# Kernel tuning notes

Hardware: AMD Instinct MI355X
Metric: run time of the kernel (lower is better)

Reference implementation:

```python
"""One layer of a hybrid decoder trunk with parallel head groups (Hymba-style).

x: (BATCH, SEQ, D_MODEL) float32 -> returns (BATCH, SEQ, D_MODEL).
Layer:
  h   = RMSNorm_pre(x)
  [q_a|k_a|v_a|q_b|k_b|v_b] = h @ W_in          (one combined projection)
  y_a = sliding-window GQA with learned sinks + ALiBi (8 q heads, 2 kv heads, window 128)
  y_b = differential attention + ALiBi (4 heads, dual 64-d q/k, 128-d v, learned lambda)
  x   = x + RMSNorm_post(concat(y_a, y_b) @ W_out)
  x   = x + RMSNorm_post(W_down(gelu(g) * v)), [g|v] = causal_dwconv3(RMSNorm_pre(x) @ W_up)
"""
import math
import jax, jax.numpy as jnp
from jax import lax
import numpy as np

D_MODEL = 1024
BATCH = 4
SEQ = 8192
DEPTH = 1

HEAD_DIM = 64
SWA_Q_HEADS = 8
SWA_KV_HEADS = 2
SWA_GROUP = SWA_Q_HEADS // SWA_KV_HEADS
WINDOW = 128
DIFF_HEADS = 4
DIFF_V_DIM = 2 * HEAD_DIM
SWA_WIDTH = SWA_Q_HEADS * HEAD_DIM
DIFF_WIDTH = DIFF_HEADS * DIFF_V_DIM
MIX_WIDTH = SWA_WIDTH + DIFF_WIDTH
QA_COLS = SWA_Q_HEADS * HEAD_DIM
KA_COLS = SWA_KV_HEADS * HEAD_DIM
VA_COLS = SWA_KV_HEADS * HEAD_DIM
QB_COLS = DIFF_HEADS * 2 * HEAD_DIM
KB_COLS = DIFF_HEADS * 2 * HEAD_DIM
VB_COLS = DIFF_HEADS * DIFF_V_DIM
IN_COLS = QA_COLS + KA_COLS + VA_COLS + QB_COLS + KB_COLS + VB_COLS
IN_SPLITS = (QA_COLS, QA_COLS + KA_COLS, QA_COLS + KA_COLS + VA_COLS,
             QA_COLS + KA_COLS + VA_COLS + QB_COLS,
             QA_COLS + KA_COLS + VA_COLS + QB_COLS + KB_COLS)
Q_BLOCK = 128
D_FF = 4 * D_MODEL
CONV_WIDTH = 3
EPS = 1e-6


def rms_norm(x, g):
    xf = x.astype(jnp.float32)
    xf = xf * lax.rsqrt(jnp.mean(xf * xf, axis=-1, keepdims=True) + EPS)
    return (xf * g.astype(jnp.float32)).astype(x.dtype)


def alibi_slopes(n):
    """Standard ALiBi geometric slopes for n heads, sorted steepest first."""
    def pow2(m):
        start = 2.0 ** (-8.0 / m)
        return [start ** (i + 1) for i in range(m)]
    if math.log2(n).is_integer():
        s = pow2(n)
    else:
        c = 2 ** int(math.floor(math.log2(n)))
        s = pow2(c) + pow2(2 * c)[0::2][: n - c]
    return np.array(sorted(s, reverse=True), dtype=np.float32)


def swa_sink_attention(q, k, v, sinks, slopes):
    """q: (B,S,Hq,dh); k,v: (B,S,Hkv,dh); sinks, slopes: (Hq,). Returns (B,S,Hq*dh)."""
    B, S = q.shape[0], q.shape[1]
    nb = S // WINDOW
    qb = q.reshape(B, nb, WINDOW, SWA_KV_HEADS, SWA_GROUP, HEAD_DIM)
    kb = k.reshape(B, nb, WINDOW, SWA_KV_HEADS, HEAD_DIM)
    vb = v.reshape(B, nb, WINDOW, SWA_KV_HEADS, HEAD_DIM)
    pad = ((0, 0), (1, 0), (0, 0), (0, 0), (0, 0))
    kk = jnp.concatenate([jnp.pad(kb, pad)[:, :-1], kb], axis=2)
    vv = jnp.concatenate([jnp.pad(vb, pad)[:, :-1], vb], axis=2)
    scores = jnp.einsum("bnqhgd,bnkhd->bnhgqk", qb, kk).astype(jnp.float32)
    scores = scores * (HEAD_DIM ** -0.5)
    qpos = jnp.arange(WINDOW)[:, None] + WINDOW
    kpos = jnp.arange(2 * WINDOW)[None, :]
    dist = qpos - kpos
    valid = (dist >= 0) & (dist < WINDOW)
    abs_k = jnp.arange(nb)[:, None, None] * WINDOW + kpos[None] - WINDOW
    valid = valid[None] & (abs_k >= 0)
    sl = slopes.reshape(SWA_KV_HEADS, SWA_GROUP)[:, :, None, None]
    scores = scores - sl * dist.astype(jnp.float32)[None, None]
    scores = jnp.where(valid[None, :, None, None], scores, -jnp.inf)
    sink = jnp.broadcast_to(
        sinks.astype(jnp.float32).reshape(1, 1, SWA_KV_HEADS, SWA_GROUP, 1, 1),
        scores.shape[:-1] + (1,))
    p = jax.nn.softmax(jnp.concatenate([scores, sink], axis=-1), axis=-1)[..., :-1]
    out = jnp.einsum("bnhgqk,bnkhd->bnqhgd", p.astype(v.dtype), vv)
    return out.reshape(B, S, SWA_Q_HEADS * HEAD_DIM)


def diff_attention(q, k, v, lam, slopes, subln_g, lambda_init):
    """q,k: (B,S,H,2,dh); v: (B,S,H,2dh); lam scalar; slopes (H,). Returns (B,S,H*2dh)."""
    B, S = q.shape[0], q.shape[1]
    nb = S // Q_BLOCK
    qb = q.reshape(B, nb, Q_BLOCK, DIFF_HEADS, 2, HEAD_DIM).transpose(1, 0, 2, 3, 4, 5)
    kpos = jnp.arange(S)

    def block(args):
        q_blk, i = args
        s = jnp.einsum("bqhmd,bkhmd->bhmqk", q_blk, k).astype(jnp.float32)
        s = s * (HEAD_DIM ** -0.5)
        dist = (i * Q_BLOCK + jnp.arange(Q_BLOCK))[:, None] - kpos[None, :]
        s = s - slopes[None, :, None, None, None] * dist.astype(jnp.float32)
        s = jnp.where(dist >= 0, s, -jnp.inf)
        p = jax.nn.softmax(s, axis=-1)
        p_diff = p[:, :, 0] - lam * p[:, :, 1]
        return jnp.einsum("bhqk,bkhe->bqhe", p_diff.astype(v.dtype), v)

    out = lax.map(block, (qb, jnp.arange(nb)))
    out = out.transpose(1, 0, 2, 3, 4).reshape(B, S, DIFF_HEADS, DIFF_V_DIM)
    out = rms_norm(out, subln_g) * (1.0 - lambda_init)
    return out.reshape(B, S, DIFF_HEADS * DIFF_V_DIM)


def conv_ffn(h, w_up, conv_w, conv_b, w_down):
    u = jnp.einsum("bsd,df->bsf", h, w_up)
    up = jnp.pad(u, ((0, 0), (CONV_WIDTH - 1, 0), (0, 0)))
    S = u.shape[1]
    c = (conv_w[0] * up[:, 0:S] + conv_w[1] * up[:, 1:S + 1]
         + conv_w[2] * up[:, 2:S + 2] + conv_b)
    g, val = jnp.split(c, 2, axis=-1)
    return jnp.einsum("bsf,fd->bsd", jax.nn.gelu(g, approximate=True) * val, w_down)


def setup_inputs(seed: int = 0) -> dict:
    key = jax.random.key(seed)
    ks = jax.random.split(key, 18)
    f32 = jnp.float32

    def nrm(k, shape, scale):
        return jax.random.normal(k, shape, f32) * scale

    def gain(k, shape):
        return 1.0 + 0.05 * jax.random.normal(k, shape, f32)

    return {
        "x": nrm(ks[0], (BATCH, SEQ, D_MODEL), 1.0),
        "attn_pre_g": gain(ks[1], (DEPTH, D_MODEL)),
        "w_in": nrm(ks[2], (DEPTH, D_MODEL, IN_COLS), D_MODEL ** -0.5),
        "swa_sinks": nrm(ks[3], (DEPTH, SWA_Q_HEADS), 0.5),
        "swa_out_g": gain(ks[4], (DEPTH, SWA_WIDTH)),
        "diff_lq1": nrm(ks[5], (DEPTH, HEAD_DIM), 0.1),
        "diff_lk1": nrm(ks[6], (DEPTH, HEAD_DIM), 0.1),
        "diff_lq2": nrm(ks[7], (DEPTH, HEAD_DIM), 0.1),
        "diff_lk2": nrm(ks[8], (DEPTH, HEAD_DIM), 0.1),
        "diff_subln_g": gain(ks[9], (DEPTH, DIFF_V_DIM)),
        "w_out": nrm(ks[10], (DEPTH, MIX_WIDTH, D_MODEL), MIX_WIDTH ** -0.5),
        "attn_post_g": gain(ks[11], (DEPTH, D_MODEL)),
        "ffn_pre_g": gain(ks[12], (DEPTH, D_MODEL)),
        "w_up": nrm(ks[13], (DEPTH, D_MODEL, 2 * D_FF), D_MODEL ** -0.5),
        "conv_w": nrm(ks[14], (DEPTH, CONV_WIDTH, 2 * D_FF), CONV_WIDTH ** -0.5),
        "conv_b": nrm(ks[15], (DEPTH, 2 * D_FF), 0.02),
        "w_down": nrm(ks[16], (DEPTH, D_FF, D_MODEL), D_FF ** -0.5),
        "ffn_post_g": gain(ks[17], (DEPTH, D_MODEL)),
    }


def reference(x, attn_pre_g, w_in, swa_sinks, swa_out_g, diff_lq1, diff_lk1, diff_lq2,
              diff_lk2, diff_subln_g, w_out, attn_post_g, ffn_pre_g, w_up, conv_w, conv_b,
              w_down, ffn_post_g):
    B, S = x.shape[0], x.shape[1]
    slopes = jnp.asarray(alibi_slopes(SWA_Q_HEADS + DIFF_HEADS))
    swa_slopes = slopes[:SWA_Q_HEADS]
    diff_slopes = slopes[SWA_Q_HEADS:]
    for layer in range(DEPTH):
        lambda_init = 0.8 - 0.6 * math.exp(-0.3 * layer)
        h = rms_norm(x, attn_pre_g[layer])
        proj = jnp.einsum("bsd,de->bse", h, w_in[layer])
        q_a, k_a, v_a, q_b, k_b, v_b = jnp.split(proj, IN_SPLITS, axis=-1)
        y_a = swa_sink_attention(
            q_a.reshape(B, S, SWA_Q_HEADS, HEAD_DIM),
            k_a.reshape(B, S, SWA_KV_HEADS, HEAD_DIM),
            v_a.reshape(B, S, SWA_KV_HEADS, HEAD_DIM),
            swa_sinks[layer], swa_slopes)
        y_a = rms_norm(y_a, swa_out_g[layer])
        lam = (jnp.exp(jnp.sum(diff_lq1[layer].astype(jnp.float32) * diff_lk1[layer].astype(jnp.float32)))
               - jnp.exp(jnp.sum(diff_lq2[layer].astype(jnp.float32) * diff_lk2[layer].astype(jnp.float32)))
               + lambda_init)
        y_b = diff_attention(
            q_b.reshape(B, S, DIFF_HEADS, 2, HEAD_DIM),
            k_b.reshape(B, S, DIFF_HEADS, 2, HEAD_DIM),
            v_b.reshape(B, S, DIFF_HEADS, DIFF_V_DIM),
            lam, diff_slopes, diff_subln_g[layer], lambda_init)
        mix = jnp.concatenate([y_a, y_b], axis=-1)
        x = x + rms_norm(jnp.einsum("bse,ed->bsd", mix, w_out[layer]), attn_post_g[layer])
        h2 = rms_norm(x, ffn_pre_g[layer])
        f = conv_ffn(h2, w_up[layer], conv_w[layer], conv_b[layer], w_down[layer])
        x = x + rms_norm(f, ffn_post_g[layer])
    return x
```

## Files before the change

### kernel.hip

```cpp
#include <hip/hip_runtime.h>
#include <hip/hip_cooperative_groups.h>
#include <hip/hip_bf16.h>
#include <cstdio>
#include <cstdint>
namespace cg = cooperative_groups;

namespace pg8 {
#define PG8_LAS __attribute__((address_space(3)))
typedef unsigned short bf16_t;
typedef short bf16x8 __attribute__((ext_vector_type(8)));
typedef float f32x4 __attribute__((ext_vector_type(4)));
typedef unsigned u32x4 __attribute__((ext_vector_type(4)));
constexpr int BM = 256, BK = 64, HALF = 128, HTB = HALF * BK * 2  , STAGE_BYTES = 8 * HTB, NXCD = 8, WGM = 8;

__host__ __device__ __forceinline__ int lds_byte(int r, int c) { const int st = (r >> 4) * 2 + (c >> 5), rr = r & 15, cc = c & 31, ob = rr * 64 + cc * 2; return st * 1024 + (ob ^ (((ob >> 9) & 1) << 5)); }
__host__ __device__ __forceinline__ void stage_rc(int b, int& R, int& C) { const int st = b / 1024, sb = b % 1024, swz = sb ^ (((sb >> 9) & 1) << 5); R = (st >> 1) * 16 + swz / 64; C = (st & 1) * 32 + (swz % 64) / 2; }
__host__ __device__ __forceinline__ int perm32(int rho) { const int n = rho >> 4, i = rho & 15; return 8 * (i >> 2) + 4 * n + (i & 3); }

struct Unit { int pm, pn; };
struct Gemm { const bf16_t* A; const bf16_t* Bt; int M, N, K; };

struct StaticOrder {
    int nM, nN, nwg, G, c;
    __host__ __device__ void init(int M, int N, int G_, int c_) { nM = M / BM; nN = N / BM; nwg = nM * nN; G = G_; c = c_; }
// ... 268 lines not shown
    float a = MX3(p0[0], p0[1], p1[0]), b = MX3(p0[2], p0[3], p1[1]); a = MX3(a, p1[2], p1[3]);
#pragma unroll
    for (int r = 4; r < 16; r += 4) { a = MX3(a, p0[r], p0[r + 1]); b = MX3(b, p0[r + 2], p0[r + 3]); a = MX3(a, p1[r], p1[r + 1]); b = MX3(b, p1[r + 2], p1[r + 3]); }
    return half_swap_max(__builtin_fmaxf(a, b)); }
#define WAIT_BAR(N) asm volatile("s_waitcnt vmcnt(" #N ") lgkmcnt(0)\n\ts_barrier" ::: "memory")
#define PKF(P, i) cvtpk(P[i], P[i + 1])

constexpr int DK_SLOT = 8192, DV_SLOT = 16384, D_LDS_K = 0, D_LDS_V = 3 * DK_SLOT;
template <int THRL>
__device__ __forceinline__ void diff_pass(int b, int h, int m, int qb, const bf16* QB, const bf16* KB, const bf16* VB, char* shm, f32x16 (&o)[4], float& l_out) {
    int tid_ = threadIdx.x; asm volatile("" : "+v"(tid_));
    const int tid = tid_, lane = tid & 63, r32 = lane & 31, hi = lane >> 5; const int wid = __builtin_amdgcn_readfirstlane(tid >> 6);
    const long rowbase = (long)b * SEQ; const int q0 = qb * 256;
    const bf16* Qw = QB + (rowbase + q0 + wid * 32) * 512 + h * 128 + m * 64;
    const char* Kt = (const char*)KB + ((size_t)((b * 4 + h) * 2 + m) * 128) * 8192 + wid * 1024 + lane * 16;
    const char* Vt = (const char*)VB + ((size_t)(b * 4 + h) * 128) * 16384 + wid * 1024 + lane * 16;
    const unsigned lds0 = (unsigned)(uintptr_t)shm;
    const unsigned kdst = lds0 + D_LDS_K + wid * 1024, vdst = lds0 + D_LDS_V + wid * 1024;
#define DMA_T(t, s) do { glds16(Kt + (size_t)(t) * 8192, (unsigned)__builtin_amdgcn_readfirstlane(kdst + (s) * DK_SLOT)); \
        glds16(Vt + (size_t)(t) * 16384, (unsigned)__builtin_amdgcn_readfirstlane(vdst + (s) * DV_SLOT)); \
        glds16(Vt + (size_t)(t) * 16384 + 8192, (unsigned)__builtin_amdgcn_readfirstlane(vdst + (s) * DV_SLOT + 8192)); } while (0)
    const lds_cptr shm3 = (lds_cptr)shm;
    const lds_cptr kp0 = shm3 + D_LDS_K + hi * 1024 + r32 * 16;
    const lds_cptr vp0 = shm3 + D_LDS_V + ((lane >> 4) & 1) * 32 + (lane & 3) * 8 + (4 * hi + ((lane & 15) >> 2)) * 64;
    const int NT = 4 * (qb + 1);
    DMA_T(0, 0); DMA_T(1, 1);
    bf16x8 qr[4];
#pragma unroll
    for (int d0 = 0; d0 < 4; ++d0) qr[d0] = *reinterpret_cast<const bf16x8*>(&Qw[(long)r32 * 512 + d0 * 16 + hi * 8]);
    const float beta = LOG2E * __builtin_amdgcn_exp2f(-(float)(5 + h));
    const float B64 = 64.f * beta, W32 = __builtin_amdgcn_exp2f(32.f * beta), Whi = hi ? __builtin_amdgcn_exp2f(4.f * beta) : 1.f;
    float Wr[16];
#pragma unroll
    for (int r = 0; r < 16; ++r) Wr[r] = __uint_as_float(__builtin_amdgcn_readfirstlane(__float_as_uint(__builtin_amdgcn_exp2f(beta * (float)((r & 3) + 8 * (r >> 2))))));
#pragma unroll
    for (int d = 0; d < 4; ++d) o[d] = f32x16{};
    float nm = 0.f, l_reg = 0.f;
    const int qrel = wid * 32 + r32;
    int slot = 0, slot2 = 2;
#pragma unroll 1
    for (int t = 0; t < NT; ++t) {
        if (t + 1 < NT) WAIT_BAR(3); else WAIT_BAR(0);
        if (t + 2 < NT) DMA_T(t + 2, slot2);
        f32x16 ci;
#pragma unroll
        for (int r = 0; r < 16; ++r) ci[r] = nm;
        f32x16 p0, p1;
        const lds_cptr kp = kp0 + slot * DK_SLOT;
        p0 = MFMA32(kfrag(kp), qr[0], ci); p1 = MFMA32(kfrag(kp + 512), qr[0], ci);
#pragma unroll
        for (int d0 = 1; d0 < 4; ++d0) { p0 = MFMA32(kfrag(kp + d0 * 2048), qr[d0], p0); p1 = MFMA32(kfrag(kp + d0 * 2048 + 512), qr[d0], p1); }
        const int jb = t - (NT - 4);
        if (jb >= 0) {
            const int kb = 64 * jb + 4 * hi;
#pragma unroll
            for (int r = 0; r < 16; ++r) { const int kv = kb + (r & 3) + 8 * (r >> 2); if (kv > qrel) p0[r] = -INFINITY; if (kv + 32 > qrel) p1[r] = -INFINITY; }
        }
        const float rm = rowmax2(p0, p1);
        const float dl = (t == 0) ? rm : ((rm > (float)THRL) ? rm : 0.f);
        const float f = (t == 0) ? 1.f : __builtin_amdgcn_exp2f(-dl);
        nm -= dl; l_reg *= f;
#pragma unroll
        for (int r = 0; r < 16; ++r) { p0[r] -= dl; p1[r] -= dl; }
        if (__any(f != 1.f)) {
#pragma unroll
            for (int d = 0; d < 4; ++d)
#pragma unroll
                for (int r = 0; r < 16; ++r) o[d][r] *= f;
        }
        float s0 = 0.f, s1 = 0.f;
#pragma unroll
        for (int r = 0; r < 16; ++r) { p0[r] = __builtin_amdgcn_exp2f(p0[r]); p1[r] = __builtin_amdgcn_exp2f(p1[r]); s0 = __builtin_fmaf(p0[r], Wr[r], s0); s1 = __builtin_fmaf(p1[r], Wr[r], s1); }
        l_reg += Whi * (s0 + W32 * s1);
        u32x4 pw[4];
        pw[0] = (u32x4){PKF(p0, 0), PKF(p0, 2), PKF(p0, 4), PKF(p0, 6)}; pw[1] = (u32x4){PKF(p0, 8), PKF(p0, 10), PKF(p0, 12), PKF(p0, 14)};
        pw[2] = (u32x4){PKF(p1, 0), PKF(p1, 2), PKF(p1, 4), PKF(p1, 6)}; pw[3] = (u32x4){PKF(p1, 8), PKF(p1, 10), PKF(p1, 12), PKF(p1, 14)};
        const lds_cptr vp = vp0 + slot * DV_SLOT;
#pragma unroll
        for (int d0 = 0; d0 < 4; ++d0) {
#pragma unroll
            for (int ks = 0; ks < 4; ++ks) {
                const s16x4 lo = vtr(vp + d0 * 4096 + ks * 1024), hv = vtr(vp + d0 * 4096 + ks * 1024 + 512);
                const bf16x8 vf = (bf16x8){lo[0], lo[1], lo[2], lo[3], hv[0], hv[1], hv[2], hv[3]};
                o[d0] = MFMA32(vf, __builtin_bit_cast(bf16x8, pw[ks]), o[d0]);
            }
            __builtin_amdgcn_sched_barrier(0);
        }
        nm += B64;
        slot = (slot == 2) ? 0 : slot + 1; slot2 = (slot2 == 2) ? 0 : slot2 + 1;
    }
    l_out = half_swap_sum(l_reg);
    WAIT_BAR(0);
#undef DMA_T
}

__device__ __forceinline__ void diff_unit(int b, int h, int qb, const bf16* QB, const bf16* KB, const bf16* VB, bf16* MIX, float* stash, float lam, const float* subg, char* shm) {
    int tid_ = threadIdx.x; asm volatile("" : "+v"(tid_));
    const int tid = tid_, lane = tid & 63, r32 = lane & 31, hi = lane >> 5; const int wid = __builtin_amdgcn_readfirstlane(tid >> 6);
    f32x16 o[4]; float l;
#pragma unroll 1
    for (int m = 0; m < 2; ++m) {
        diff_pass<6>(b, h, m, qb, QB, KB, VB, shm, o, l);
        if (m == 0) {
            const float rl = __builtin_amdgcn_rcpf(l);
            f32x4* st = (f32x4*)stash + tid * 16;
#pragma unroll
            for (int d = 0; d < 4; ++d)
#pragma unroll
                for (int g = 0; g < 4; ++g) st[d * 4 + g] = (f32x4){o[d][4 * g] * rl, o[d][4 * g + 1] * rl, o[d][4 * g + 2] * rl, o[d][4 * g + 3] * rl};
        } else {
            const float rl = lam * __builtin_amdgcn_rcpf(l);
            const f32x4* st = (const f32x4*)stash + tid * 16; float ss = 0.f;
#pragma unroll
            for (int d = 0; d < 4; ++d)
#pragma unroll
                for (int g = 0; g < 4; ++g) { const f32x4 a = st[d * 4 + g];
#pragma unroll
                    for (int e = 0; e < 4; ++e) { const float v = a[e] - o[d][4 * g + e] * rl; o[d][4 * g + e] = v; ss = __builtin_fmaf(v, v, ss); } }
            ss = half_swap_sum(ss);
            const float rs = 0.8f * __builtin_amdgcn_rsqf(ss * (1.0f / 128.0f) + 1e-6f);
            bf16* orow = MIX + ((long)b * SEQ + qb * 256 + wid * 32 + r32) * 1024 + 512 + h * 128 + 4 * hi;
#pragma unroll
            for (int d = 0; d < 4; ++d)
#pragma unroll
                for (int g = 0; g < 4; ++g) { const f32x4 gg = *(const f32x4*)(subg + 32 * d + 8 * g + 4 * hi);
                    u32x2 w; w.x = cvtpk(o[d][4 * g] * rs * gg[0], o[d][4 * g + 1] * rs * gg[1]); w.y = cvtpk(o[d][4 * g + 2] * rs * gg[2], o[d][4 * g + 3] * rs * gg[3]);
                    *(u32x2*)(orow + 32 * d + 8 * g) = w; }
        }
    }
}

__device__ __forceinline__ void swa_unit(int b, int nb, const bf16* QA, const bf16* KA, const bf16* VA, bf16* MIX, const float* sinks, const float* gain, char* shm, int ss_off) {
    int tid_ = threadIdx.x; asm volatile("" : "+v"(tid_));
    const int tid = tid_, lane = tid & 63, r32 = lane & 31, hi = lane >> 5; const int wid = __builtin_amdgcn_readfirstlane(tid >> 6);
    const long t0 = (long)b * SEQ + nb * 128;
    LAS char* sh = (LAS char*)shm;
#pragma unroll 4
    for (int i = 0; i < 16; ++i) {
        const int p = i * 512 + tid, kvh = p >> 12, rem = p & 4095, isV = rem >> 11, r2 = rem & 2047, key = r2 >> 3, c = r2 & 7;
        const bool valid = (nb > 0) || key >= 128;
        const bf16* src = (isV ? VA : KA) + (t0 - 128 + key) * 128 + kvh * 64 + c * 8;
        u32x4 v = (u32x4){0u, 0u, 0u, 0u}; if (valid) v = *(const u32x4*)src;
        const int dst = isV ? (65536 + kvh * 32768 + (c >> 2) * 16384 + (key >> 4) * 1024 + (key & 15) * 64 + (c & 3) * 16) : (kvh * 32768 + c * 4096 + key * 16);
        *(LAS u32x4*)(sh + dst) = v;
    }
    __syncthreads();
    const int hq = wid, kvh = wid >> 2;
    const float slope2 = LOG2E * __builtin_amdgcn_exp2f(-0.5f * (float)(hq + 1)), sink2 = sinks[hq] * LOG2E;
    const lds_cptr Kf = (lds_cptr)shm + kvh * 32768 + hi * 4096 + r32 * 16;
    const lds_cptr Vf = (lds_cptr)shm + 65536 + kvh * 32768 + ((lane >> 4) & 1) * 32 + (lane & 3) * 8 + (4 * hi + ((lane & 15) >> 2)) * 64;
    LAS float* SS = (LAS float*)(sh + ss_off);
    for (int i = 0; i < 4; ++i) {
        const bf16* Qw = QA + (t0 + 32 * i + r32) * 512 + hq * 64 + hi * 8;
        bf16x8 qr[4];
#pragma unroll
        for (int d0 = 0; d0 < 4; ++d0) qr[d0] = *reinterpret_cast<const bf16x8*>(Qw + d0 * 16);
        f32x16 s[5];
#pragma unroll
        for (int c5 = 0; c5 < 5; ++c5) {
            const int ch = i + c5; const lds_cptr kp = Kf + ch * 512;
            f32x16 a = f32x16{};
#pragma unroll
            for (int d0 = 0; d0 < 4; ++d0) a = MFMA32(kfrag(kp + d0 * 8192), qr[d0], a);
            const int base = 128 + 32 * i + r32 - 32 * ch - 4 * hi;
#pragma unroll
            for (int r = 0; r < 16; ++r) { const int dist = base - ((r & 3) + 8 * (r >> 2)); const int fk = 32 * ch + 4 * hi + (r & 3) + 8 * (r >> 2);
                const bool ok = dist >= 0 && dist < 128 && (nb > 0 || fk >= 128);
                a[r] = ok ? a[r] - slope2 * (float)dist : -INFINITY; }
            s[c5] = a;
        }
        float mx = sink2;
#pragma unroll
        for (int c5 = 0; c5 < 5; ++c5)
#pragma unroll
            for (int r = 0; r < 16; r += 2) mx = MX3(mx, s[c5][r], s[c5][r + 1]);
        mx = half_swap_max(mx);
        float ls = 0.f;
#pragma unroll
        for (int c5 = 0; c5 < 5; ++c5)
#pragma unroll
            for (int r = 0; r < 16; ++r) { s[c5][r] = __builtin_amdgcn_exp2f(s[c5][r] - mx); ls += s[c5][r]; }
        ls = half_swap_sum(ls) + __builtin_amdgcn_exp2f(sink2 - mx);
        f32x16 o[2]; o[0] = f32x16{}; o[1] = f32x16{};
#pragma unroll
        for (int c5 = 0; c5 < 5; ++c5)
#pragma unroll
            for (int k2 = 0; k2 < 2; ++k2) {
                const u32x4 pw = (u32x4){PKF(s[c5], 8 * k2), PKF(s[c5], 8 * k2 + 2), PKF(s[c5], 8 * k2 + 4), PKF(s[c5], 8 * k2 + 6)};
                const int kg = 2 * (i + c5) + k2;
#pragma unroll
                for (int d0 = 0; d0 < 2; ++d0) {
                    const s16x4 lo = vtr(Vf + d0 * 16384 + kg * 1024), hv = vtr(Vf + d0 * 16384 + kg * 1024 + 512);
                    const bf16x8 vf = (bf16x8){lo[0], lo[1], lo[2], lo[3], hv[0], hv[1], hv[2], hv[3]};
                    o[d0] = MFMA32(vf, __builtin_bit_cast(bf16x8, pw), o[d0]);
                }
            }
        const float rl = __builtin_amdgcn_rcpf(ls); float ss = 0.f;
        bf16* orow = MIX + (t0 + 32 * i + r32) * 1024 + hq * 64 + 4 * hi;
#pragma unroll
        for (int d0 = 0; d0 < 2; ++d0)
#pragma unroll
            for (int g = 0; g < 4; ++g) {
                const float y0 = o[d0][4 * g] * rl, y1 = o[d0][4 * g + 1] * rl, y2 = o[d0][4 * g + 2] * rl, y3 = o[d0][4 * g + 3] * rl;
                ss += (y0 * y0 + y1 * y1) + (y2 * y2 + y3 * y3);
                u32x2 w; w.x = cvtpk(y0, y1); w.y = cvtpk(y2, y3); *(u32x2*)(orow + 32 * d0 + 8 * g) = w; }
        ss = half_swap_sum(ss);
        if (hi == 0) SS[(32 * i + r32) * 8 + hq] = ss;
    }
    __syncthreads();
#pragma unroll 4
    for (int i = 0; i < 16; ++i) {
        const int idx = i * 512 + tid, row = idx >> 6, chn = idx & 63;
        const f32x4 sa = *(const LAS f32x4*)(SS + row * 8), sb = *(const LAS f32x4*)(SS + row * 8 + 4);
        const float tot = (sa[0] + sa[1]) + (sa[2] + sa[3]) + (sb[0] + sb[1]) + (sb[2] + sb[3]);
        const float rr = __builtin_amdgcn_rsqf(tot * (1.0f / 512.0f) + 1e-6f);
        u32x4* pp = (u32x4*)(MIX + (t0 + row) * 1024 + chn * 8); const u32x4 v = *pp;
        const f32x4 g0 = *(const f32x4*)(gain + chn * 8), g1 = *(const f32x4*)(gain + chn * 8 + 4);
        u32x4 w;
        w.x = cvtpk(__uint_as_float(v.x << 16) * rr * g0[0], __uint_as_float(v.x & 0xffff0000u) * rr * g0[1]);
        w.y = cvtpk(__uint_as_float(v.y << 16) * rr * g0[2], __uint_as_float(v.y & 0xffff0000u) * rr * g0[3]);
        w.z = cvtpk(__uint_as_float(v.z << 16) * rr * g1[0], __uint_as_float(v.z & 0xffff0000u) * rr * g1[1]);
        w.w = cvtpk(__uint_as_float(v.w << 16) * rr * g1[2], __uint_as_float(v.w & 0xffff0000u) * rr * g1[3]);
        *pp = w;
    }
    __syncthreads();
}
#undef WAIT_BAR
#undef PKF
#undef MX3
#undef MFMA32
}

constexpr int NWAVES = 8;
constexpr int BATCH = 4, SEQ = 8192, DM = 1024, MTOK = BATCH * SEQ;
constexpr int NPROJ = 2304, DFF = 4096, NUP = 2 * DFF;
constexpr float EPS = 1e-6f, LOG2E_F = 1.4426950408889634f, QSCALE = 0.125f * 1.4426950408889634f;
constexpr size_t MiB = 1u << 20;
constexpr size_t WS_CTL = 0, WS_WIN = 1 * MiB, WS_WOUT = 6 * MiB, WS_WUP = 8 * MiB, WS_WDN = 24 * MiB, WS_XN = 32 * MiB;
constexpr size_t WS_QA = 96 * MiB, WS_KA = 128 * MiB, WS_VA = 136 * MiB, WS_QB = 144 * MiB, WS_KB = 176 * MiB, WS_VB = 208 * MiB, WS_MIX = 240 * MiB, WS_STASH = 304 * MiB;
constexpr size_t WS_ORAW = 96 * MiB, WS_ACT = 96 * MiB, WS_UB = 352 * MiB, WS_FRAW = 384 * MiB, WS_END = 448 * MiB;
constexpr int RING_BYTES = 131072, SS_OFF = RING_BYTES, LDS_BYTES = 147456;

#define GAS __attribute__((address_space(1)))
typedef unsigned short bf16;
typedef unsigned v4u __attribute__((ext_vector_type(4)));
typedef unsigned v2u __attribute__((ext_vector_type(2)));
typedef float f32x4 __attribute__((ext_vector_type(4)));
#define LDS_WAIT() asm volatile("s_waitcnt lgkmcnt(0)" ::: "memory")
__device__ __forceinline__ unsigned f2bf(float f) { unsigned u = __builtin_bit_cast(unsigned, f); return (u + 0x7fffu + ((u >> 16) & 1u)) >> 16; }
__device__ __forceinline__ unsigned pk2(float lo, float hi) { return f2bf(lo) | (f2bf(hi) << 16); }
__device__ __forceinline__ float bflo(unsigned w) { return __uint_as_float(w << 16); }
__device__ __forceinline__ float bfhi(unsigned w) { return __uint_as_float(w & 0xffff0000u); }
__device__ __forceinline__ float wave_sum(float v) {
#pragma unroll
    for (int o = 1; o < 64; o <<= 1) v += __shfl_xor(v, o);
    return v;
}
template <int MODE>
__device__ __forceinline__ void p0_transpose_item(const float* W, int K, int N, bf16* WT, const float* gain, LAS float* scr, int item, int lane) {
    const int nblk = N / 32, kb = item / nblk, nb = item % nblk, k0 = 64 * kb, n0 = 32 * nb;
#pragma unroll 8
    for (int i = 0; i < 32; ++i) { const int kk = 2 * i + (lane >> 5); float w = W[(size_t)(k0 + kk) * N + n0 + (lane & 31)]; if (MODE != 0) w *= gain[k0 + kk]; scr[kk * 33 + (lane & 31)] = w; }
    LDS_WAIT(); asm volatile("" ::: "memory");
    float cs = 1.f; if (MODE == 1) { if (n0 < 512 || (n0 >= 768 && n0 < 1280)) cs = QSCALE; }
    int r0 = n0; if (MODE == 2) { const int f = n0 & 4095; r0 = (f >> 7) * 256 + ((n0 >= 4096) ? 128 : 0) + (f & 127); }
    const int c = lane & 7;
#pragma unroll
    for (int j = 0; j < 4; ++j) { const int n = (lane >> 3) + 8 * j; const LAS float* s = scr + (8 * c) * 33 + n;
        v4u o; o.x = pk2(s[0 * 33] * cs, s[1 * 33] * cs); o.y = pk2(s[2 * 33] * cs, s[3 * 33] * cs); o.z = pk2(s[4 * 33] * cs, s[5 * 33] * cs); o.w = pk2(s[6 * 33] * cs, s[7 * 33] * cs);
        *(GAS v4u*)(WT + (size_t)(r0 + n) * K + k0 + 8 * c) = o; }
    LDS_WAIT(); asm volatile("" ::: "memory");
}
__device__ __forceinline__ void rms_row_to_bf16(const float* xrow, bf16* orow, int lane) {
    const GAS f32x4* xr = (const GAS f32x4*)xrow + lane;
    f32x4 v[4]; float s = 0.f;
#pragma unroll
    for (int j = 0; j < 4; ++j) { v[j] = xr[64 * j]; s += (v[j].x * v[j].x + v[j].y * v[j].y) + (v[j].z * v[j].z + v[j].w * v[j].w); }
    const float r = 1.0f / sqrtf(wave_sum(s) * (1.f / DM) + EPS);
    GAS v2u* o8 = (GAS v2u*)orow + lane;
#pragma unroll
    for (int j = 0; j < 4; ++j) { v2u w; w.x = pk2(v[j].x * r, v[j].y * r); w.y = pk2(v[j].z * r, v[j].w * r); o8[64 * j] = w; }
}
template <bool WITH_XN>
__device__ __forceinline__ void post_row(const bf16* raw, const float* base, const float* g, float* out, bf16* xn, int lane) {
    const GAS v2u* rr = (const GAS v2u*)raw + lane; const GAS f32x4* br = (const GAS f32x4*)base + lane; const GAS f32x4* gr = (const GAS f32x4*)g + lane;
    f32x4 o[4], xb[4]; float s = 0.f;
#pragma unroll
    for (int j = 0; j < 4; ++j) { const v2u w = rr[64 * j]; o[j] = (f32x4){bflo(w.x), bfhi(w.x), bflo(w.y), bfhi(w.y)}; xb[j] = br[64 * j]; s += (o[j].x * o[j].x + o[j].y * o[j].y) + (o[j].z * o[j].z + o[j].w * o[j].w); }
    const float r = 1.0f / sqrtf(wave_sum(s) * (1.f / DM) + EPS);
    float s2 = 0.f; GAS f32x4* orow = (GAS f32x4*)out + lane;
#pragma unroll
    for (int j = 0; j < 4; ++j) { const f32x4 gg = gr[64 * j]; xb[j] = xb[j] + o[j] * r * gg; orow[64 * j] = xb[j]; s2 += (xb[j].x * xb[j].x + xb[j].y * xb[j].y) + (xb[j].z * xb[j].z + xb[j].w * xb[j].w); }
    if (WITH_XN) {
        const float r2 = 1.0f / sqrtf(wave_sum(s2) * (1.f / DM) + EPS);
        GAS v2u* o8 = (GAS v2u*)xn + lane;
#pragma unroll
        for (int j = 0; j < 4; ++j) { v2u w; w.x = pk2(xb[j].x * r2, xb[j].y * r2); w.y = pk2(xb[j].z * r2, xb[j].w * r2); o8[64 * j] = w; }
    }
}

#ifndef PHASE_MASK
#define PHASE_MASK 0x1ff
#endif
#define PH(k) if ((PHASE_MASK >> (k)) & 1)
#define PHASE_LOCALS \
    int tid = threadIdx.x; asm volatile("" : "+v"(tid)); \
    const int lane = tid & 63, wave = __builtin_amdgcn_readfirstlane(tid >> 6); \
    int G = gridDim.x, bx = blockIdx.x; asm volatile("" : "+s"(G), "+s"(bx)); \
    const int vcu = (G % 8 == 0) ? (bx % 8) * (G / 8) + bx / 8 : bx; \
    unsigned char* ws = args.ws; asm volatile("" : "+s"(ws)); \
    const float* x = args.in[0]; \
    bf16* Wt_in = (bf16*)(ws + WS_WIN); bf16* Wt_out = (bf16*)(ws + WS_WOUT); bf16* Wt_up = (bf16*)(ws + WS_WUP); bf16* Wt_dn = (bf16*)(ws + WS_WDN); \
    bf16* XN = (bf16*)(ws + WS_XN); \
    bf16* QA = (bf16*)(ws + WS_QA); bf16* KA = (bf16*)(ws + WS_KA); bf16* VA = (bf16*)(ws + WS_VA); \
    bf16* QB = (bf16*)(ws + WS_QB); bf16* KB = (bf16*)(ws + WS_KB); bf16* VB = (bf16*)(ws + WS_VB); \
    bf16* MIX = (bf16*)(ws + WS_MIX); float* STASH = (float*)(ws + WS_STASH); \
    bf16* ORAW = (bf16*)(ws + WS_ORAW); bf16* ACT = (bf16*)(ws + WS_ACT); float* UB = (float*)(ws + WS_UB); bf16* FRAW = (bf16*)(ws + WS_FRAW); \
    LAS unsigned char* ldsl = (LAS unsigned char*)lds; \
    const int gw = vcu * NWAVES + wave, NGW = G * NWAVES; \
    (void)lane; (void)x; (void)Wt_in; (void)Wt_out; (void)Wt_up; (void)Wt_dn; (void)XN; (void)QA; (void)KA; (void)VA; (void)QB; (void)KB; (void)VB; (void)MIX; (void)STASH; (void)ORAW; (void)ACT; (void)UB; (void)FRAW; (void)ldsl; (void)gw; (void)NGW;
struct Args { const float* in[18]; float* out; unsigned char* ws; };

__global__ void __launch_bounds__(NWAVES * 64, 2) hymba_fwd(Args args) {
    extern __shared__ __attribute__((aligned(16))) unsigned char lds[];
    cg::grid_group grid = cg::this_grid();
    PH(0) { PHASE_LOCALS
        LAS float* scr = (LAS float*)(ldsl + wave * 16384);
        constexpr int I_IN = (DM / 64) * (NPROJ / 32), I_OUT = (DM / 64) * (DM / 32), I_UP = (DM / 64) * (NUP / 32), I_DN = (DFF / 64) * (DM / 32);
        constexpr int NITEMS = I_IN + I_OUT + I_UP + I_DN;
        for (int it = gw; it < NITEMS; it += NGW) {
            int r = it;
            if (r < I_IN) { p0_transpose_item<1>(args.in[2], DM, NPROJ, Wt_in, args.in[1], scr, r, lane); continue; } r -= I_IN;
            if (r < I_OUT) { p0_transpose_item<0>(args.in[10], DM, DM, Wt_out, nullptr, scr, r, lane); continue; } r -= I_OUT;
            if (r < I_UP) { p0_transpose_item<2>(args.in[13], DM, NUP, Wt_up, args.in[12], scr, r, lane); continue; } r -= I_UP;
            p0_transpose_item<0>(args.in[16], DFF, DM, Wt_dn, nullptr, scr, r, lane);
        }
        for (int m = gw; m < MTOK; m += NGW) rms_row_to_bf16(x + (size_t)m * DM, XN + (size_t)m * DM, lane);
    }
    grid.sync();

    PH(1) { PHASE_LOCALS
        pg8::Gemm g{XN, Wt_in, MTOK, NPROJ, DM}; pg8::StaticOrder S; S.init(MTOK, NPROJ, G, bx);
        pg8::EpiProj E{QA, KA, VA, QB, KB, VB};
        pg8::gemm_phase<pg8::EpiProj, pg8::StaticOrder, true, true>(ldsl, g, S, E);
    }
    grid.sync();

    PH(2) { PHASE_LOCALS
        const float d1 = wave_sum(args.in[5][lane] * args.in[6][lane]), d2 = wave_sum(args.in[7][lane] * args.in[8][lane]);
        const float lam = __expf(d1) - __expf(d2) + 0.2f;
#ifndef ATT_NO_SWA
        for (int u = vcu; u < BATCH * (SEQ / 128); u += G)
            att::swa_unit(u / (SEQ / 128), u % (SEQ / 128), QA, KA, VA, MIX, args.in[3], args.in[4], (char*)lds, SS_OFF);
#endif
#ifndef ATT_NO_DIFF
        for (int v = vcu; v < 256; v += G) {
            const int bh = v >> 4, s = v & 15;
            att::diff_unit(bh >> 2, bh & 3, s, QB, KB, VB, MIX, STASH + (size_t)bx * 32768, lam, args.in[9], (char*)lds);
            att::diff_unit(bh >> 2, bh & 3, 31 - s, QB, KB, VB, MIX, STASH + (size_t)bx * 32768, lam, args.in[9], (char*)lds);
        }
#endif
    }
    grid.sync();

    PH(3) { PHASE_LOCALS
        pg8::Gemm g{MIX, Wt_out, MTOK, DM, DM}; pg8::StaticOrder S; S.init(MTOK, DM, G, bx);
        pg8::EpiBf16<0> E{ORAW, DM, nullptr, 0, 0, 1.f};
        pg8::gemm_phase<pg8::EpiBf16<0>, pg8::StaticOrder, true, true>(ldsl, g, S, E);
    }
    grid.sync();
    PH(4) { PHASE_LOCALS
        for (int m = gw; m < MTOK; m += NGW) post_row<true>(ORAW + (size_t)m * DM, x + (size_t)m * DM, args.in[11], args.out + (size_t)m * DM, XN + (size_t)m * DM, lane); }
    grid.sync();

    PH(5) { PHASE_LOCALS
        pg8::Gemm g{XN, Wt_up, MTOK, NUP, DM}; pg8::StaticOrder S; S.init(MTOK, NUP, G, bx);
        pg8::EpiConv E{ACT, UB, args.in[14], args.in[15]};
        pg8::gemm_phase<pg8::EpiConv, pg8::StaticOrder, true, true, true>(ldsl, g, S, E);
    }
    grid.sync();
    PH(6) { PHASE_LOCALS
        const float* cw = args.in[14]; const float* cb = args.in[15];
        for (int it = bx * 512 + tid; it < 256 * 1024; it += G * 512) {
            const int span = it >> 10, f = (it & 1023) * 4;
            if ((span & 63) == 0) continue;
            const float* us = UB + (size_t)(span * 4) * 8192 + f; const float* up = UB + (size_t)((span - 1) * 4) * 8192 + f;
            float a0[4], a1[4];
            f32x4 cg0, cg1, cv0, cv1;
            { const f32x4 w0 = *(const f32x4*)(cw + f), w1 = *(const f32x4*)(cw + 8192 + f), w2 = *(const f32x4*)(cw + 16384 + f), bb = *(const f32x4*)(cb + f);
              const f32x4 u0 = *(const f32x4*)us, u1 = *(const f32x4*)(us + 8192), um2 = *(const f32x4*)(up + 2 * 8192), um1 = *(const f32x4*)(up + 3 * 8192);
              cg0 = bb + w2 * u0 + w1 * um1 + w0 * um2; cg1 = bb + w2 * u1 + w1 * u0 + w0 * um1; }
            { const f32x4 w0 = *(const f32x4*)(cw + 4096 + f), w1 = *(const f32x4*)(cw + 8192 + 4096 + f), w2 = *(const f32x4*)(cw + 16384 + 4096 + f), bb = *(const f32x4*)(cb + 4096 + f);
              const f32x4 u0 = *(const f32x4*)(us + 4096), u1 = *(const f32x4*)(us + 8192 + 4096), um2 = *(const f32x4*)(up + 2 * 8192 + 4096), um1 = *(const f32x4*)(up + 3 * 8192 + 4096);
              cv0 = bb + w2 * u0 + w1 * um1 + w0 * um2; cv1 = bb + w2 * u1 + w1 * u0 + w0 * um1; }
#pragma unroll
            for (int e = 0; e < 4; ++e) { a0[e] = pg8::gelu_tanh_gate(cg0[e]) * cv0[e]; a1[e] = pg8::gelu_tanh_gate(cg1[e]) * cv1[e]; }
            v2u w0; w0.x = pk2(a0[0], a0[1]); w0.y = pk2(a0[2], a0[3]); v2u w1; w1.x = pk2(a1[0], a1[1]); w1.y = pk2(a1[2], a1[3]);
            *(v2u*)(ACT + (size_t)(span * 128) * DFF + f) = w0; *(v2u*)(ACT + (size_t)(span * 128 + 1) * DFF + f) = w1;
        }
    }
    grid.sync();

    PH(7) { PHASE_LOCALS
        pg8::Gemm g{ACT, Wt_dn, MTOK, DM, DFF}; pg8::StaticOrder S; S.init(MTOK, DM, G, bx);
        pg8::EpiBf16<0> E{FRAW, DM, nullptr, 0, 0, 1.f};
        pg8::gemm_phase<pg8::EpiBf16<0>, pg8::StaticOrder, true, true>(ldsl, g, S, E);
    }
    grid.sync();
    PH(8) { PHASE_LOCALS
        for (int m = gw; m < MTOK; m += NGW) post_row<false>(FRAW + (size_t)m * DM, args.out + (size_t)m * DM, args.in[17], args.out + (size_t)m * DM, nullptr, lane); }
}

extern "C" void kernel_launch(void* const* d_in, const int* in_sizes, int n_in, void* d_out, int out_size, void* d_ws, size_t ws_size, hipStream_t stream) {
    static int grid = 0;
    if (grid == 0) {
        if (n_in != 18 || in_sizes[0] != MTOK * DM || out_size != MTOK * DM || ws_size < WS_END) {
            fprintf(stderr, "kernel_launch: unexpected problem shape (n_in %d, in0 %d, out %d, ws %zu); nothing launched\n", n_in, n_in > 0 ? in_sizes[0] : -1, out_size, ws_size); grid = -1; return; }
        int dev = 0, cus = 0, per_cu = 0;
        if (hipGetDevice(&dev) != hipSuccess || hipDeviceGetAttribute(&cus, hipDeviceAttributeMultiprocessorCount, dev) != hipSuccess) { grid = -1; return; }
        if (hipFuncSetAttribute((const void*)hymba_fwd, hipFuncAttributeMaxDynamicSharedMemorySize, LDS_BYTES) != hipSuccess) { fprintf(stderr, "kernel_launch: hipFuncSetAttribute failed\n"); grid = -1; return; }
        if (hipOccupancyMaxActiveBlocksPerMultiprocessor(&per_cu, (const void*)hymba_fwd, NWAVES * 64, LDS_BYTES) != hipSuccess || per_cu < 1) { fprintf(stderr, "kernel_launch: occupancy query says %d blocks per CU\n", per_cu); per_cu = 1; }
        (void)hipGetLastError();
        grid = cus;
    }
    if (grid < 0) return;
    Args a{};
    for (int i = 0; i < 18; ++i) a.in[i] = (const float*)d_in[i];
    a.out = (float*)d_out; a.ws = (unsigned char*)d_ws;
    void* kargs[] = {&a};
    hipError_t e = hipLaunchCooperativeKernel((const void*)hymba_fwd, dim3(grid), dim3(NWAVES * 64), kargs, LDS_BYTES, stream);
    if (e != hipSuccess) fprintf(stderr, "kernel_launch: cooperative launch failed: %s (grid %d)\n", hipGetErrorString(e), grid);
}
```

Before: 1.933 ms.

## Replace cooperative grid.sync with hierarchical per-XCD atomic barrier

Swaps the cooperative-groups grid barrier for a custom two-level barrier. Blocks first sync within their XCD via per-XCD counters, then one leader per XCD syncs at a top-level counter. The goal is cheaper grid-wide synchronisation between the nine phases by cutting cross-die atomic contention. It adds a memset of the control area before each launch, spin-timeout fallbacks, and REPEAT_MASK debug macros that are off by default. Risks include memory-ordering bugs and the extra memset launch.

```diff
diff --git a/kernel.hip b/kernel.hip
--- a/kernel.hip
+++ b/kernel.hip
@@ -594,7 +594,81 @@
 #ifndef PHASE_MASK
 #define PHASE_MASK 0x1ff
 #endif
-#define PH(k) if ((PHASE_MASK >> (k)) & 1)
+#ifndef REPEAT_MASK
+#define REPEAT_MASK 0
+#endif
+#define REP(k) for (int rep_ = 0; rep_ <= ((REPEAT_MASK >> (k)) & 1); ++rep_)
+#define PH(k) if ((PHASE_MASK >> (k)) & 1) REP(k)
+#define XB_TMO      128
+#define XB_XCNT(j)  (256  + 64 * (j))
+#define XB_XSUB(j)  (1280 + 64 * (j))
+#define XB_XGEN(j)  (2304 + 64 * (j))
+#define XB_TOP      3328
+#define XB_TOPGEN   3392
+#define XCD_BAR_WORDS 3456
+#define XB_SPIN_CAP (1u << 18)
+
+__device__ __forceinline__ unsigned xb_ld(unsigned* p)              { return __hip_atomic_load(p, __ATOMIC_RELAXED, __HIP_MEMORY_SCOPE_AGENT); }
+__device__ __forceinline__ unsigned xb_add(unsigned* p, unsigned v) { return __hip_atomic_fetch_add(p, v, __ATOMIC_RELAXED, __HIP_MEMORY_SCOPE_AGENT); }
+__device__ __forceinline__ unsigned xb_xcc_id() { return (unsigned)__builtin_amdgcn_s_getreg((3 << 11) | 20) & 0xFu; }
+#define XB_SPIN(cond, bar) do { unsigned _sp = 0; while (cond) { __builtin_amdgcn_s_sleep(1); \
+    if ((++_sp & 255u) == 0u) { if (xb_ld(&(bar)[XB_TMO])) break; if (_sp > XB_SPIN_CAP) { atomicAdd(&(bar)[XB_TMO], 1u); break; } } } } while (0)
+
+struct XcdBarrier {
+    unsigned* bar; unsigned x;
+    volatile LAS unsigned* st;
+};
+
+__device__ __forceinline__ XcdBarrier xcd_barrier_post(unsigned* bar, volatile LAS unsigned* st) {
+    XcdBarrier b; b.bar = bar; b.x = xb_xcc_id(); b.st = st;
+    if (threadIdx.x == 0) (void)xb_add(&bar[XB_XCNT(b.x)], 1u);
+    return b;
+}
+__device__ __forceinline__ void xcd_barrier_complete(unsigned* bar, unsigned x, unsigned& nloc, unsigned& nx) {
+    const unsigned G = gridDim.x * gridDim.y * gridDim.z;
+    unsigned sum, cnt, mine, sp = 0u;
+    for (;;) {
+        sum = 0u; cnt = 0u; mine = 0u;
+#pragma unroll
+        for (unsigned j = 0; j < 16; ++j) { const unsigned c = xb_ld(&bar[XB_XCNT(j)]); sum += c; cnt += (c > 0u) ? 1u : 0u; mine = (j == x) ? c : mine; }
+        if (sum == G) break;
+        __builtin_amdgcn_s_sleep(1);
+        if ((++sp & 255u) == 0u) { if (xb_ld(&bar[XB_TMO])) break; if (sp > XB_SPIN_CAP) { atomicAdd(&bar[XB_TMO], 1u); break; } }
+    }
+    nloc = mine > 0u ? mine : 1u; nx = cnt > 0u ? cnt : 1u;
+}
+
+__device__ __forceinline__ void xcd_barrier(const XcdBarrier& b) {
+    asm volatile("s_waitcnt vmcnt(0)" ::: "memory");
+    __syncthreads();
+    if (threadIdx.x == 0) {
+        unsigned* bar = b.bar;
+        __builtin_amdgcn_s_waitcnt(0);
+        unsigned nloc = b.st[0], nx = b.st[1];
+        if (nloc == 0u) { xcd_barrier_complete(bar, b.x, nloc, nx); b.st[0] = nloc; b.st[1] = nx; }
+        const unsigned old = xb_add(&bar[XB_XSUB(b.x)], 1u);
+        const unsigned gen = old / nloc;
+        if (old + 1u == (gen + 1u) * nloc) {
+            __builtin_amdgcn_fence(__ATOMIC_RELEASE, "agent");
+            asm volatile("s_waitcnt vmcnt(0)" ::: "memory");
+            const unsigned og = xb_add(&bar[XB_TOP], 1u);
+            const unsigned tg = og / nx;
+            if (og + 1u == (tg + 1u) * nx) xb_add(&bar[XB_TOPGEN], 1u);
+            else XB_SPIN(xb_ld(&bar[XB_TOPGEN]) == tg, bar);
+            __builtin_amdgcn_fence(__ATOMIC_ACQUIRE, "agent");
+            xb_add(&bar[XB_XGEN(b.x)], 1u);
+            asm volatile("s_waitcnt vmcnt(0)" ::: "memory");
+        } else {
+            XB_SPIN(xb_ld(&bar[XB_XGEN(b.x)]) == gen, bar);
+            __builtin_amdgcn_fence(__ATOMIC_ACQUIRE, "agent");
+            asm volatile("s_waitcnt vmcnt(0)" ::: "memory");
+        }
+    }
+    __syncthreads();
+}
+
+constexpr int MISC_OFF = RING_BYTES + 4096;
+#define GRID_BAR() do { XcdBarrier b_; b_.bar = (unsigned*)(args.ws + WS_CTL); b_.x = xb_xcc_id(); b_.st = (volatile LAS unsigned*)((LAS unsigned char*)lds + MISC_OFF) + 8; xcd_barrier(b_); } while (0)
 #define PHASE_LOCALS \
     int tid = threadIdx.x; asm volatile("" : "+v"(tid)); \
     const int lane = tid & 63, wave = __builtin_amdgcn_readfirstlane(tid >> 6); \
@@ -615,7 +689,8 @@
 
 __global__ void __launch_bounds__(NWAVES * 64, 2) hymba_fwd(Args args) {
     extern __shared__ __attribute__((aligned(16))) unsigned char lds[];
-    cg::grid_group grid = cg::this_grid();
+    { volatile LAS unsigned* misc = (volatile LAS unsigned*)((LAS unsigned char*)lds + MISC_OFF); if (threadIdx.x < 32) misc[threadIdx.x] = 0u; __syncthreads();
+      (void)xcd_barrier_post((unsigned*)(args.ws + WS_CTL), misc + 8); }
     PH(0) { PHASE_LOCALS
         LAS float* scr = (LAS float*)(ldsl + wave * 16384);
         constexpr int I_IN = (DM / 64) * (NPROJ / 32), I_OUT = (DM / 64) * (DM / 32), I_UP = (DM / 64) * (NUP / 32), I_DN = (DFF / 64) * (DM / 32);
@@ -629,20 +704,20 @@
         }
         for (int m = gw; m < MTOK; m += NGW) rms_row_to_bf16(x + (size_t)m * DM, XN + (size_t)m * DM, lane);
     }
-    grid.sync();
+    GRID_BAR();
 
     PH(1) { PHASE_LOCALS
         pg8::Gemm g{XN, Wt_in, MTOK, NPROJ, DM}; pg8::StaticOrder S; S.init(MTOK, NPROJ, G, bx);
         pg8::EpiProj E{QA, KA, VA, QB, KB, VB};
         pg8::gemm_phase<pg8::EpiProj, pg8::StaticOrder, true, true>(ldsl, g, S, E);
     }
-    grid.sync();
+    GRID_BAR();
 
     PH(2) { PHASE_LOCALS
         const float d1 = wave_sum(args.in[5][lane] * args.in[6][lane]), d2 = wave_sum(args.in[7][lane] * args.in[8][lane]);
         const float lam = __expf(d1) - __expf(d2) + 0.2f;
 #ifndef ATT_NO_SWA
-        for (int u = vcu; u < BATCH * (SEQ / 128); u += G)
+        REP(9) for (int u = vcu; u < BATCH * (SEQ / 128); u += G)
             att::swa_unit(u / (SEQ / 128), u % (SEQ / 128), QA, KA, VA, MIX, args.in[3], args.in[4], (char*)lds, SS_OFF);
 #endif
 #ifndef ATT_NO_DIFF
@@ -653,24 +728,24 @@
         }
 #endif
     }
-    grid.sync();
+    GRID_BAR();
 
     PH(3) { PHASE_LOCALS
         pg8::Gemm g{MIX, Wt_out, MTOK, DM, DM}; pg8::StaticOrder S; S.init(MTOK, DM, G, bx);
         pg8::EpiBf16<0> E{ORAW, DM, nullptr, 0, 0, 1.f};
         pg8::gemm_phase<pg8::EpiBf16<0>, pg8::StaticOrder, true, true>(ldsl, g, S, E);
     }
-    grid.sync();
+    GRID_BAR();
     PH(4) { PHASE_LOCALS
         for (int m = gw; m < MTOK; m += NGW) post_row<true>(ORAW + (size_t)m * DM, x + (size_t)m * DM, args.in[11], args.out + (size_t)m * DM, XN + (size_t)m * DM, lane); }
-    grid.sync();
+    GRID_BAR();
 
     PH(5) { PHASE_LOCALS
         pg8::Gemm g{XN, Wt_up, MTOK, NUP, DM}; pg8::StaticOrder S; S.init(MTOK, NUP, G, bx);
         pg8::EpiConv E{ACT, UB, args.in[14], args.in[15]};
         pg8::gemm_phase<pg8::EpiConv, pg8::StaticOrder, true, true, true>(ldsl, g, S, E);
     }
-    grid.sync();
+    GRID_BAR();
     PH(6) { PHASE_LOCALS
         const float* cw = args.in[14]; const float* cb = args.in[15];
         for (int it = bx * 512 + tid; it < 256 * 1024; it += G * 512) {
@@ -691,14 +766,14 @@
             *(v2u*)(ACT + (size_t)(span * 128) * DFF + f) = w0; *(v2u*)(ACT + (size_t)(span * 128 + 1) * DFF + f) = w1;
         }
     }
-    grid.sync();
+    GRID_BAR();
 
     PH(7) { PHASE_LOCALS
         pg8::Gemm g{ACT, Wt_dn, MTOK, DM, DFF}; pg8::StaticOrder S; S.init(MTOK, DM, G, bx);
         pg8::EpiBf16<0> E{FRAW, DM, nullptr, 0, 0, 1.f};
         pg8::gemm_phase<pg8::EpiBf16<0>, pg8::StaticOrder, true, true>(ldsl, g, S, E);
     }
-    grid.sync();
+    GRID_BAR();
     PH(8) { PHASE_LOCALS
         for (int m = gw; m < MTOK; m += NGW) post_row<false>(FRAW + (size_t)m * DM, args.out + (size_t)m * DM, args.in[17], args.out + (size_t)m * DM, nullptr, lane); }
 }
@@ -716,6 +791,7 @@
         grid = cus;
     }
     if (grid < 0) return;
+    if (hipMemsetAsync((char*)d_ws + WS_CTL, 0, 65536, stream) != hipSuccess) { fprintf(stderr, "kernel_launch: hipMemsetAsync failed\n"); return; }
     Args a{};
     for (int i = 0; i < 18; ++i) a.in[i] = (const float*)d_in[i];
     a.out = (float*)d_out; a.ws = (unsigned char*)d_ws;
```

New measurement: 1.752 ms. 9.4% less time.
